# Kernel tuning notes

Hardware: AMD Instinct MI355X
Metric: run time of the kernel (lower is better)

Reference implementation:

```python
"""Bidirectional hybrid encoder trunk: DEPTH post-norm (DeepNorm) layers.

Each layer: one combined input projection of the residual stream x (B,S,D) whose
columns are partitioned among three parallel head groups, which all read the same
(post-normalised) stream:
  A) differential softmax attention, 4 heads (rotary, theta=10000), width 512
  B) FNet Fourier mixing, 4 channel groups of 64: Re(2-D DFT over (positions,
     group channels)) followed by a per-group linear map, width 256
  C) bidirectional gated linear attention (GLA, chunked), 4 heads, width 256;
     one forward and one backward scan with separate low-rank decay gates, summed
Group outputs are concatenated (512+256+256 = D) into ONE output projection, then
x <- LayerNorm(alpha*x + mixer(x)); x <- LayerNorm(alpha*x + SwiGLU(x)).
Input x: (BATCH, SEQ, D_MODEL) float32. Output: (BATCH, SEQ, D_MODEL).
"""
import math
import jax, jax.numpy as jnp
from jax import lax
import numpy as np

D_MODEL = 1024
BATCH = 8
SEQ = 2048
DEPTH = 2

DIFF_HEADS = 4
DIFF_QK_DIM = D_MODEL // 16
DIFF_V_DIM = 2 * DIFF_QK_DIM
DIFF_WIDTH = DIFF_HEADS * DIFF_V_DIM
DIFF_QK_COLS = DIFF_HEADS * 2 * DIFF_QK_DIM
Q_BLOCK = 128
ROPE_THETA = 10000.0
FOURIER_GROUPS = 4
FOURIER_GROUP_DIM = D_MODEL // 16
FOURIER_WIDTH = FOURIER_GROUPS * FOURIER_GROUP_DIM
GLA_HEADS = 4
GLA_V_DIM = D_MODEL // 16
GLA_K_DIM = GLA_V_DIM // 2
GLA_WIDTH = GLA_HEADS * GLA_V_DIM
GLA_K_COLS = GLA_HEADS * GLA_K_DIM
GLA_GATE_RANK = 16
GLA_GATE_TAU = 16.0
GLA_CHUNK = 64
IN_WIDTH = 3 * DIFF_QK_COLS + FOURIER_WIDTH + 2 * GLA_K_COLS + 2 * GLA_WIDTH + 2 * GLA_GATE_RANK
MIX_WIDTH = DIFF_WIDTH + FOURIER_WIDTH + GLA_WIDTH
FFN_HIDDEN = ((math.ceil(8 * D_MODEL / 3) + 255) // 256) * 256
DEEPNORM_ALPHA = (2 * DEPTH) ** 0.25
DEEPNORM_BETA = (8 * DEPTH) ** -0.25
LN_EPS = 1e-5


def layer_norm(x, g, b):
    xf = x.astype(jnp.float32)
    mu = jnp.mean(xf, axis=-1, keepdims=True)
    var = jnp.mean(jnp.square(xf - mu), axis=-1, keepdims=True)
    y = (xf - mu) * lax.rsqrt(var + LN_EPS)
    return (y * g.astype(jnp.float32) + b.astype(jnp.float32)).astype(x.dtype)


def rms_norm(x, g):
    xf = x.astype(jnp.float32)
    y = xf * lax.rsqrt(jnp.mean(jnp.square(xf), axis=-1, keepdims=True) + LN_EPS)
    return (y * g.astype(jnp.float32)).astype(x.dtype)


def rope_tables(seq_len, dim):
    pos = jnp.arange(seq_len, dtype=jnp.float32)
    inv_freq = ROPE_THETA ** (-jnp.arange(0, dim, 2, dtype=jnp.float32) / dim)
    ang = pos[:, None] * inv_freq[None, :]
    return jnp.cos(ang), jnp.sin(ang)


def apply_rope(t, cos, sin):
    tf = t.astype(jnp.float32)
    half = tf.shape[-1] // 2
    t1, t2 = tf[..., :half], tf[..., half:]
    c = cos[None, :, None, None, :]
    s = sin[None, :, None, None, :]
    return jnp.concatenate([t1 * c - t2 * s, t2 * c + t1 * s], axis=-1).astype(t.dtype)


def split_in_proj(h):
    sizes = (DIFF_QK_COLS, DIFF_QK_COLS, DIFF_WIDTH, FOURIER_WIDTH,
             GLA_K_COLS, GLA_K_COLS, GLA_WIDTH, GLA_WIDTH, 2 * GLA_GATE_RANK)
    idx = np.cumsum(sizes)[:-1].tolist()
    return jnp.split(h, idx, axis=-1)


def diff_attention(q, k, v, lam_params, lam_init, g, cos, sin):
    B, S, _ = q.shape
    qh = apply_rope(q.reshape(B, S, DIFF_HEADS, 2, DIFF_QK_DIM), cos, sin)
    kh = apply_rope(k.reshape(B, S, DIFF_HEADS, 2, DIFF_QK_DIM), cos, sin)
    vh = v.reshape(B, S, DIFF_HEADS, DIFF_V_DIM)
    lp = lam_params.astype(jnp.float32)
    lam = jnp.exp(jnp.sum(lp[0] * lp[1])) - jnp.exp(jnp.sum(lp[2] * lp[3])) + lam_init
    scale = DIFF_QK_DIM ** -0.5
    nb = S // Q_BLOCK
    qb = jnp.moveaxis(qh.reshape(B, nb, Q_BLOCK, DIFF_HEADS, 2, DIFF_QK_DIM), 1, 0)

    def block(qi):
        s = jnp.einsum('bqhmd,bkhmd->bhmqk', qi, kh,
                       preferred_element_type=jnp.float32) * scale
        p = jax.nn.softmax(s, axis=-1)
        a = p[:, :, 0] - lam * p[:, :, 1]
        return jnp.einsum('bhqk,bkhe->bqhe', a.astype(vh.dtype), vh)

    o = lax.map(block, qb)
    o = jnp.moveaxis(o, 0, 1).reshape(B, S, DIFF_HEADS, DIFF_V_DIM)
    o = rms_norm(o, g) * (1.0 - lam_init)
    return o.reshape(B, S, DIFF_WIDTH)


def fourier_mix(u, w):
    B, S, _ = u.shape
    uf = u.astype(jnp.float32).reshape(B, S, FOURIER_GROUPS, FOURIER_GROUP_DIM)
    z = jnp.fft.fft2(uf, axes=(1, 3), norm='ortho').real
    y = jnp.einsum('bsgc,gce->bsge', z.astype(u.dtype), w)
    return y.reshape(B, S, FOURIER_WIDTH)


def gla_causal_chunked(q, k, v, g):
    B, H, S, dk = q.shape
    dv = v.shape[-1]
    C = GLA_CHUNK
    N = S // C
    q = q.reshape(B, H, N, C, dk)
    k = k.reshape(B, H, N, C, dk)
    v = v.reshape(B, H, N, C, dv)
    b = lax.cumsum(g.reshape(B, H, N, C, dk), axis=3)
    q_t = q * jnp.exp(b)
    k_t = k * jnp.exp(-b)
    mask = jnp.tril(jnp.ones((C, C), jnp.float32))
    a = jnp.einsum('bhncd,bhned->bhnce', q_t, k_t) * mask
    o_intra = jnp.einsum('bhnce,bhnev->bhncv', a, v)
    b_last = b[:, :, :, -1:, :]
    chunk_kv = jnp.einsum('bhncd,bhncv->bhndv', k * jnp.exp(b_last - b), v)
    chunk_decay = jnp.exp(b_last[:, :, :, 0, :])

    def step(state, inp):
        dec, kv = inp
        return dec[..., None] * state + kv, state

    init = jnp.zeros((B, H, dk, dv), jnp.float32)
    _, s_prev = lax.scan(step, init, (jnp.moveaxis(chunk_decay, 2, 0),
                                      jnp.moveaxis(chunk_kv, 2, 0)))
    s_prev = jnp.moveaxis(s_prev, 0, 2)
    o_inter = jnp.einsum('bhncd,bhndv->bhncv', q_t, s_prev)
    return (o_intra + o_inter).reshape(B, H, S, dv)


def gla_bidirectional(q, k, v, r, z, w2, b2, g):
    B, S, _ = q.shape

    def heads(t, d):
        return t.astype(jnp.float32).reshape(B, S, GLA_HEADS, d).transpose(0, 2, 1, 3)

    qh = heads(q, GLA_K_DIM) * GLA_K_DIM ** -0.5
    kh = heads(k, GLA_K_DIM)
    vh = heads(v, GLA_V_DIM)
    zz = z.astype(jnp.float32).reshape(B, S, 2, GLA_GATE_RANK)
    logit = jnp.einsum('bsdr,drk->dbsk', zz, w2.astype(jnp.float32)) \
        + b2.astype(jnp.float32)[:, None, None, :]
    log_a = jax.nn.log_sigmoid(logit) / GLA_GATE_TAU
    ga_f = heads(log_a[0], GLA_K_DIM)
    ga_b = heads(log_a[1], GLA_K_DIM)
    flip = lambda t: jnp.flip(t, axis=2)
    o_f = gla_causal_chunked(qh, kh, vh, ga_f)
    o_b = flip(gla_causal_chunked(flip(qh), flip(kh), flip(vh), flip(ga_b)))
    o = (o_f + o_b).transpose(0, 2, 1, 3)
    gate = jax.nn.silu(r.astype(jnp.float32)).reshape(B, S, GLA_HEADS, GLA_V_DIM)
    o = rms_norm(o, g) * gate
    return o.reshape(B, S, GLA_WIDTH).astype(q.dtype)


def hybrid_mixer(x, w_in, lam_params, lam_init, diff_g, fourier_w, gla_w2, gla_b2,
                 gla_g, w_out, cos, sin):
    h = jnp.einsum('bsd,de->bse', x, w_in)
    dq, dk, dv, fu, gq, gk, gv, gr, gz = split_in_proj(h)
    o_diff = diff_attention(dq, dk, dv, lam_params, lam_init, diff_g, cos, sin)
    o_four = fourier_mix(fu, fourier_w)
    o_gla = gla_bidirectional(gq, gk, gv, gr, gz, gla_w2, gla_b2, gla_g)
    o = jnp.concatenate([o_diff, o_four.astype(o_diff.dtype), o_gla.astype(o_diff.dtype)], axis=-1)
    return jnp.einsum('bse,ed->bsd', o, w_out)


def swiglu_ffn(x, w_gate, w_up, w_down):
    hg = jnp.einsum('bsd,df->bsf', x, w_gate)
    hu = jnp.einsum('bsd,df->bsf', x, w_up)
    return jnp.einsum('bsf,fd->bsd', jax.nn.silu(hg) * hu, w_down)


def setup_inputs(seed: int = 0) -> dict:
    key = jax.random.key(seed)
    ks = jax.random.split(key, 16)
    f32 = jnp.float32
    nrm = lambda k, shape: jax.random.normal(k, shape, f32)
    x = nrm(ks[0], (BATCH, SEQ, D_MODEL))
    col_scale = jnp.concatenate([
        jnp.ones((2 * DIFF_QK_COLS,), f32),
        jnp.full((DIFF_WIDTH,), DEEPNORM_BETA, f32),
        jnp.ones((FOURIER_WIDTH + 2 * GLA_K_COLS,), f32),
        jnp.full((GLA_WIDTH,), DEEPNORM_BETA, f32),
        jnp.ones((GLA_WIDTH + 2 * GLA_GATE_RANK,), f32)])
    w_in = nrm(ks[1], (DEPTH, D_MODEL, IN_WIDTH)) * (D_MODEL ** -0.5) * col_scale
    diff_lambda = nrm(ks[2], (DEPTH, 4, DIFF_QK_DIM)) * 0.1
    diff_norm_g = 1.0 + 0.02 * nrm(ks[3], (DEPTH, DIFF_V_DIM))
    fourier_w = nrm(ks[4], (DEPTH, FOURIER_GROUPS, FOURIER_GROUP_DIM, FOURIER_GROUP_DIM)) \
        * (FOURIER_GROUP_DIM ** -0.5)
    gla_gate_w2 = nrm(ks[5], (DEPTH, 2, GLA_GATE_RANK, GLA_K_COLS)) * (GLA_GATE_RANK ** -0.5)
    gla_gate_b2 = 0.1 * nrm(ks[6], (DEPTH, 2, GLA_K_COLS))
    gla_norm_g = 1.0 + 0.02 * nrm(ks[7], (DEPTH, GLA_V_DIM))
    w_out = nrm(ks[8], (DEPTH, MIX_WIDTH, D_MODEL)) * (MIX_WIDTH ** -0.5) * DEEPNORM_BETA
    ln1_g = 1.0 + 0.02 * nrm(ks[9], (DEPTH, D_MODEL))
    ln1_b = 0.02 * nrm(ks[10], (DEPTH, D_MODEL))
    ffn_w_gate = nrm(ks[11], (DEPTH, D_MODEL, FFN_HIDDEN)) * (D_MODEL ** -0.5)
    ffn_w_up = nrm(ks[12], (DEPTH, D_MODEL, FFN_HIDDEN)) * (D_MODEL ** -0.5)
    ffn_w_down = nrm(ks[13], (DEPTH, FFN_HIDDEN, D_MODEL)) * (FFN_HIDDEN ** -0.5) * DEEPNORM_BETA
    ln2_g = 1.0 + 0.02 * nrm(ks[14], (DEPTH, D_MODEL))
    ln2_b = 0.02 * nrm(ks[15], (DEPTH, D_MODEL))
    return {"x": x, "w_in": w_in, "diff_lambda": diff_lambda, "diff_norm_g": diff_norm_g,
            "fourier_w": fourier_w, "gla_gate_w2": gla_gate_w2, "gla_gate_b2": gla_gate_b2,
            "gla_norm_g": gla_norm_g, "w_out": w_out, "ln1_g": ln1_g, "ln1_b": ln1_b,
            "ffn_w_gate": ffn_w_gate, "ffn_w_up": ffn_w_up, "ffn_w_down": ffn_w_down,
            "ln2_g": ln2_g, "ln2_b": ln2_b}


def reference(x, w_in, diff_lambda, diff_norm_g, fourier_w, gla_gate_w2, gla_gate_b2,
              gla_norm_g, w_out, ln1_g, ln1_b, ffn_w_gate, ffn_w_up, ffn_w_down,
              ln2_g, ln2_b):
    cos, sin = rope_tables(x.shape[1], DIFF_QK_DIM)
    for l in range(DEPTH):
        lam_init = 0.8 - 0.6 * math.exp(-0.3 * l)
        m = hybrid_mixer(x, w_in[l], diff_lambda[l], lam_init, diff_norm_g[l], fourier_w[l],
                         gla_gate_w2[l], gla_gate_b2[l], gla_norm_g[l], w_out[l], cos, sin)
        x = layer_norm(DEEPNORM_ALPHA * x + m.astype(x.dtype), ln1_g[l], ln1_b[l])
        f = swiglu_ffn(x, ffn_w_gate[l], ffn_w_up[l], ffn_w_down[l])
        x = layer_norm(DEEPNORM_ALPHA * x + f.astype(x.dtype), ln2_g[l], ln2_b[l])
    return x
```

## Files before the change

### kernel.hip

```cpp
#include <hip/hip_runtime.h>
#include <cstdint>
#include <cstdio>
#include <cmath>

typedef unsigned short bf16_t;
namespace cfg {
constexpr int B = 8, S = 2048, D = 1024, T = B * S, L = 2;
constexpr int INW = 2592, NIN = 3072, FF = 2816, NGU = 2 * FF;
constexpr float ALPHA = 1.41421356237309515f;
constexpr float EPS = 1e-5f;
constexpr float QSCALE = 0.125f * 1.4426950408889634f;
constexpr float GQSCALE = 0.17677669529663687f;
constexpr size_t MiB = 1u << 20;
constexpr size_t WS_CTL = 0;
constexpr size_t WS_VEC = 1 * MiB;
constexpr size_t V_ROPEC = WS_VEC, V_ROPES = WS_VEC + 256 * 1024, V_MF = WS_VEC + 512 * 1024;
constexpr size_t V_C1IN = WS_VEC + 768 * 1024, V_C2IN = V_C1IN + 24 * 1024, V_C1GU = V_C2IN + 24 * 1024, V_C2GU = V_C1GU + 44 * 1024;
constexpr size_t WS_WIN = 2 * MiB, WS_WOUT = 14 * MiB, WS_WGU = 18 * MiB, WS_WDN = 40 * MiB, WS_TAB = 51 * MiB;
constexpr size_t SZ_WIN = 6 * MiB, SZ_WOUT = 2 * MiB, SZ_WGU = 11 * MiB, SZ_WDN = 5632 * 1024;
constexpr size_t WS_XB = 67 * MiB;
constexpr size_t WS_Y1 = 99 * MiB, WS_Q = 99 * MiB, WS_K = 115 * MiB, WS_V = 131 * MiB, WS_XT = 147 * MiB;
constexpr size_t WS_ACT = 163 * MiB, WS_GQK = 163 * MiB, WS_GV = 171 * MiB, WS_GR = 179 * MiB, WS_GL = 187 * MiB, WS_OC = 203 * MiB, WS_OF = 235 * MiB;
constexpr size_t WS_ST1 = 251 * MiB, WS_ST2 = 253 * MiB, WS_DEC = 255 * MiB, WS_END = 256 * MiB;
}
using namespace cfg;

__device__ __forceinline__ float bf2f(bf16_t v) { return __uint_as_float((unsigned)v << 16); }
__device__ __forceinline__ bf16_t f2bf(float f) { unsigned u = __float_as_uint(f); return (bf16_t)((u + 0x7fffu + ((u >> 16) & 1u)) >> 16); }


template <int M> __device__ __forceinline__ float xadd(float v) {
    if constexpr (M == 32) { auto r = __builtin_amdgcn_permlane32_swap(__float_as_uint(v), __float_as_uint(v), false, false); return __uint_as_float(r[0]) + __uint_as_float(r[1]); }
    else return v + __int_as_float(__builtin_amdgcn_ds_swizzle(__float_as_int(v), (M << 10) | 0x1f));
}
struct RowStat { float mu, rstd; };
__device__ __forceinline__ RowStat row_stat(const float* ST, int row) {
    float s = 0.f, ss = 0.f;
    for (int i = 0; i < 8; ++i) { const float4 a = *(const float4*)(ST + (size_t)row * 32 + 4 * i); s += a.x + a.z; ss += a.y + a.w; }
    const float mu = s * (1.f / 1024.f); const float var = ss * (1.f / 1024.f) - mu * mu;
    RowStat r; r.mu = mu; r.rstd = rsqrtf(fmaxf(var, 0.f) + EPS); return r;
}
namespace pg8 {
#define PG8_LAS __attribute__((address_space(3)))
typedef unsigned short bf16_t;
typedef short bf16x8 __attribute__((ext_vector_type(8)));
typedef float f32x4 __attribute__((ext_vector_type(4)));
typedef unsigned u32x4 __attribute__((ext_vector_type(4)));
constexpr int BM = 256, BK = 64, HALF = 128, HTB = HALF * BK * 2  , STAGE_BYTES = 8 * HTB, NXCD = 8, WGM = 8;

__host__ __device__ __forceinline__ int lds_byte(int r, int c) { const int st = (r >> 4) * 2 + (c >> 5), rr = r & 15, cc = c & 31, ob = rr * 64 + cc * 2; return st * 1024 + (ob ^ (((ob >> 9) & 1) << 5)); }
__host__ __device__ __forceinline__ void stage_rc(int b, int& R, int& C) { const int st = b / 1024, sb = b % 1024, swz = sb ^ (((sb >> 9) & 1) << 5); R = (st >> 1) * 16 + swz / 64; C = (st & 1) * 32 + (swz % 64) / 2; }
__host__ __device__ __forceinline__ int perm32(int rho) { const int n = rho >> 4, i = rho & 15; return 8 * (i >> 2) + 4 * n + (i & 3); }

struct Unit { int pm, pn; };
struct Gemm { const bf16_t* A; const bf16_t* Bt; int M, N, K; };
// ... 181 lines not shown
                    } else { const float* c1 = (const float*)(ws + cfg::V_C1IN) + l * cfg::NIN + pn * 256 + cw; const float* c2 = (const float*)(ws + cfg::V_C2IN) + l * cfg::NIN + pn * 256 + cw;
                        k1[bj][n] = *(const f32x4*)(c1 + 128 * bj + 4 * n); k2[bj][n] = *(const f32x4*)(c2 + 128 * bj + 4 * n); } } }
        if constexpr (KIND == 6) {
#pragma unroll
            for (int bj = 0; bj < 2; ++bj)
#pragma unroll
                for (int n = 0; n < 2; ++n) bias[bj][n] = *(const f32x4*)(b2 + 128 * bj + cw + 4 * n); }
#pragma unroll
        for (int i = 0; i < 8; ++i) {
            const int ai = i >> 2, m = i & 3, row = row0 + 128 * ai + 16 * m, pos = row & 2047;
            if (i < 7) nxt = load_row<KIND>(row0 + 128 * ((i + 1) >> 2) + 16 * ((i + 1) & 3), invf);
            f32x4 v[2][2];
            if (st) { typedef float f32x2 __attribute__((ext_vector_type(2))); const f32x2 t2 = *(const PG8_LAS f32x2*)(rsl + 2 * (128 * ai + 64 * wr + 16 * m + fr)); RS rs; rs.a = t2[0]; rs.b = t2[1];
#pragma unroll
                for (int bj = 0; bj < 2; ++bj)
#pragma unroll
                    for (int n = 0; n < 2; ++n) v[bj][n] = rs.a * acc[ai][bj][m][n] + (rs.b * k1[bj][n] + k2[bj][n]);
            } else {
#pragma unroll
                for (int bj = 0; bj < 2; ++bj)
#pragma unroll
                    for (int n = 0; n < 2; ++n) v[bj][n] = acc[ai][bj][m][n]; }
            if constexpr (KIND == 0) {
                f32x4 a0 = v[0][0] * cur.rc[0] - v[1][0] * cur.rsn[0], a1 = v[0][1] * cur.rc[1] - v[1][1] * cur.rsn[1];
                f32x4 b0 = v[1][0] * cur.rc[0] + v[0][0] * cur.rsn[0], b1 = v[1][1] * cur.rc[1] + v[0][1] * cur.rsn[1];
                a0 = a0 * qs; a1 = a1 * qs; b0 = b0 * qs; b1 = b1 * qs;
                bf16_t* dst = (bf16_t*)(ws + (pn < 2 ? cfg::WS_Q : cfg::WS_K)) + (size_t)row * 512 + (4 * (pn & 1) + wc) * 64 + 8 * fq;
                st8(dst, a0, a1); st8(dst + 32, b0, b1);
            } else if constexpr (KIND == 1) {
                bf16_t* dst = (bf16_t*)(ws + cfg::WS_V) + (size_t)row * 512 + (pn - 4) * 256 + cw; st8(dst, v[0][0], v[0][1]); st8(dst + 128, v[1][0], v[1][1]);
            } else if constexpr (KIND == 2) {
                bf16_t* dst = (bf16_t*)(ws + cfg::WS_TAB) + (size_t)row * 512 + (pn - 6) * 256 + cw; st8(dst, v[0][0], v[0][1]); st8(dst + 128, v[1][0], v[1][1]);
            } else if constexpr (KIND == 3) {
                bf16_t* dst = (bf16_t*)(ws + cfg::WS_GQK) + (size_t)row * 256 + cw; st8(dst, v[0][0] * cfg::GQSCALE, v[0][1] * cfg::GQSCALE); st8(dst + 128, v[1][0], v[1][1]);
            } else if constexpr (KIND == 4) {
                bf16_t* dst = (bf16_t*)(ws + cfg::WS_GV) + (size_t)row * 256 + cw; st8(dst, v[0][0], v[0][1]); st8(dst + 128, v[1][0], v[1][1]);
            } else if constexpr (KIND == 5) {
                bf16_t* dst = (bf16_t*)(ws + cfg::WS_GR) + (size_t)row * 256 + cw;
#pragma unroll
                for (int bj = 0; bj < 2; ++bj) { f32x4 x0 = v[bj][0], x1 = v[bj][1];
#pragma unroll
                    for (int e = 0; e < 4; ++e) { x0[e] = fsilu(x0[e]); x1[e] = fsilu(x1[e]); } st8(dst + 128 * bj, x0, x1); }
            } else {
                float* dst = (float*)(ws + cfg::WS_GL) + (size_t)row * 256 + cw;
#pragma unroll
                for (int bj = 0; bj < 2; ++bj)
#pragma unroll
                    for (int n = 0; n < 2; ++n) { f32x4 x = v[bj][n] + bias[bj][n];
#pragma unroll
                        for (int e = 0; e < 4; ++e) x[e] = flogsig16(x[e]); *(f32x4*)(dst + 128 * bj + 4 * n) = x; }
            }
            if (i < 7) cur = nxt;
        }
    }
    __device__ __forceinline__ void operator()(const f32x4 (&acc)[2][2][4][2], const Unit& u, int wr, int wc, int fr, int fq) const {
        asm volatile("" : "+v"(fr), "+v"(fq));
        unsigned zo = 0u; asm volatile("" : "+s"(zo)); FEpiIn me = *this; me.ws = ws + zo;
        const int pn = u.pn;
        if (pn < 4) me.rows<0>(acc, u, wr, wc, fr, fq); else if (pn < 6) me.rows<1>(acc, u, wr, wc, fr, fq); else if (pn < 8) me.rows<2>(acc, u, wr, wc, fr, fq);
        else if (pn == 8) me.rows<3>(acc, u, wr, wc, fr, fq); else if (pn == 9) me.rows<4>(acc, u, wr, wc, fr, fq); else if (pn == 10) me.rows<5>(acc, u, wr, wc, fr, fq); else me.rows<6>(acc, u, wr, wc, fr, fq);
    }
};
struct FEpiRes {
    static constexpr bool PERM = true, AFTER_DRAIN = false;
    const PG8_LAS float* stprev;
    const float* g; const float* bb; bf16_t* XB; float* ST;
    struct RowLd { u32x4 xb[2]; };
    __device__ __forceinline__ RowLd load_row(int row, int col0, int fq) const {
        RowLd r; const size_t off = (size_t)row * 1024 + col0;
        r.xb[0] = *(const u32x4*)(XB + off); r.xb[1] = *(const u32x4*)(XB + off + 128);
        return r;
    }
    __device__ __forceinline__ void operator()(const f32x4 (&acc)[2][2][4][2], const Unit& u, int wr, int wc, int fr, int fq) const {
        asm volatile("" : "+v"(fr), "+v"(fq));
        const int col0 = u.pn * BM + 32 * wc + 8 * fq, row0 = u.pm * BM + 64 * wr + fr;
        f32x4 gv[2][2], bv[2][2];
        RowLd cur = load_row(row0, col0, fq), nxt;
// ... 239 lines not shown
using att::bf16x8; using att::s16x4; using att::f32x16; using att::u32x4; using att::crow; using att::cvtpk; using att::tr_read;
typedef float f32x4 __attribute__((ext_vector_type(4)));
typedef unsigned u32x2 __attribute__((ext_vector_type(2)));
#define GLAS __attribute__((address_space(3)))
constexpr int KT_STRIDE = 144;
constexpr int A_KT = 0, A_V = 36864, A_BEND = A_V + 32768;
constexpr int B_QT = 0, B_KT = 32768, B_V = 65536, B_SC = 98304;
__device__ __forceinline__ int v_st64(int k, int c) { const int kk = (k & ~0xC) | ((k & 4) << 1) | ((k & 8) >> 1); return ((kk >> 3) * 2 + (c >> 5)) * 512 + ((kk & 7) * 32 + (c & 31)) * 2; }
constexpr int v_off64(int d0, int ks, int half) { return d0 * 512 + ks * 2048 + half * 1024; }
__device__ __forceinline__ float bf2f_(unsigned short v) { return __uint_as_float((unsigned)v << 16); }
__device__ __forceinline__ void load_v_tile(const bf16_t* __restrict__ src, GLAS unsigned char* dst, int lane) {
    u32x4 tv[8];
#pragma unroll
    for (int i = 0; i < 8; ++i) { const int row = (lane >> 3) + 8 * i, ch = lane & 7; tv[i] = *(const u32x4*)(src + (size_t)row * 256 + ch * 8); }
#pragma unroll
    for (int i = 0; i < 8; ++i) { const int row = (lane >> 3) + 8 * i, ch = lane & 7; *(GLAS u32x4*)(dst + v_st64(row, ch * 8)) = tv[i]; }
}
#define GLA_PK(L, H) (bf16x8){L[0], L[1], L[2], L[3], H[0], H[1], H[2], H[3]}
#define GLA_MM4(o0, o1, vb, AF) do { \
    const s16x4 l00 = tr_read<v_off64(0, 0, 0)>(vb), h00 = tr_read<v_off64(0, 0, 1)>(vb), l01 = tr_read<v_off64(0, 1, 0)>(vb), h01 = tr_read<v_off64(0, 1, 1)>(vb); \
    const s16x4 l02 = tr_read<v_off64(0, 2, 0)>(vb), h02 = tr_read<v_off64(0, 2, 1)>(vb), l03 = tr_read<v_off64(0, 3, 0)>(vb), h03 = tr_read<v_off64(0, 3, 1)>(vb); \
    const s16x4 l10 = tr_read<v_off64(1, 0, 0)>(vb), h10 = tr_read<v_off64(1, 0, 1)>(vb), l11 = tr_read<v_off64(1, 1, 0)>(vb), h11 = tr_read<v_off64(1, 1, 1)>(vb); \
    const s16x4 l12 = tr_read<v_off64(1, 2, 0)>(vb), h12 = tr_read<v_off64(1, 2, 1)>(vb), l13 = tr_read<v_off64(1, 3, 0)>(vb), h13 = tr_read<v_off64(1, 3, 1)>(vb); \
    asm volatile("s_waitcnt lgkmcnt(0)" ::: "memory"); __builtin_amdgcn_sched_barrier(0); \
    o0 = __builtin_amdgcn_mfma_f32_32x32x16_bf16(AF(0), GLA_PK(l00, h00), o0, 0, 0, 0); o1 = __builtin_amdgcn_mfma_f32_32x32x16_bf16(AF(0), GLA_PK(l10, h10), o1, 0, 0, 0); \
    o0 = __builtin_amdgcn_mfma_f32_32x32x16_bf16(AF(1), GLA_PK(l01, h01), o0, 0, 0, 0); o1 = __builtin_amdgcn_mfma_f32_32x32x16_bf16(AF(1), GLA_PK(l11, h11), o1, 0, 0, 0); \
    o0 = __builtin_amdgcn_mfma_f32_32x32x16_bf16(AF(2), GLA_PK(l02, h02), o0, 0, 0, 0); o1 = __builtin_amdgcn_mfma_f32_32x32x16_bf16(AF(2), GLA_PK(l12, h12), o1, 0, 0, 0); \
    o0 = __builtin_amdgcn_mfma_f32_32x32x16_bf16(AF(3), GLA_PK(l03, h03), o0, 0, 0, 0); o1 = __builtin_amdgcn_mfma_f32_32x32x16_bf16(AF(3), GLA_PK(l13, h13), o1, 0, 0, 0); } while (0)
__device__ __forceinline__ bf16x8 afrag_tr(const GLAS unsigned char* row, int ks, int hi) { return *(const GLAS bf16x8*)(row + (16 * ks + 8 * hi) * 2); }

__device__ __forceinline__ void gla_a_item(int b, int h, int g, unsigned char* ws, GLAS unsigned char* lds) {
    int tid_o = threadIdx.x; asm volatile("" : "+v"(tid_o));
    const int tid = tid_o, wave = __builtin_amdgcn_readfirstlane(tid >> 6), lane = tid & 63, r32 = lane & 31, hi = lane >> 5;
    const float* GL = (const float*)(ws + cfg::WS_GL); const bf16_t* GQK = (const bf16_t*)(ws + cfg::WS_GQK); const bf16_t* GV = (const bf16_t*)(ws + cfg::WS_GV);
    float* KVC = (float*)(ws + cfg::WS_OF); float* DEC = (float*)(ws + cfg::WS_DEC);
    const size_t tok0 = (size_t)b * 2048 + g * 256;
    GLAS float* bend_s = (GLAS float*)(lds + A_BEND);
    if (wave < 4) {
        const int c = wave, dir = lane >> 5, d = lane & 31;
        const float* gl = GL + (tok0 + c * 64) * 256 + dir * 128 + h * 32 + d; const bf16_t* kp = GQK + (tok0 + c * 64) * 256 + 128 + h * 32 + d;
        GLAS unsigned char* row = lds + A_KT + ((c * 2 + dir) * 32 + d) * KT_STRIDE; float bsum = 0.f; float gA[8], gB[8]; unsigned short kA[8], kB[8];
#define GLA_LOAD(G, K, blk) do { const int t0_ = dir ? 56 - 8 * (blk) : 8 * (blk); _Pragma("unroll") for (int i = 0; i < 8; ++i) { G[i] = gl[(size_t)(t0_ + i) * 256]; K[i] = kp[(size_t)(t0_ + i) * 256]; } } while (0)
#define GLA_PROC(G, K, blk) do { const int t0_ = dir ? 56 - 8 * (blk) : 8 * (blk); float kt[8]; \
            if (dir == 0) { _Pragma("unroll") for (int i = 0; i < 8; ++i) { bsum += G[i]; kt[i] = bf2f_(K[i]) * __expf(-bsum); } } \
            else { _Pragma("unroll") for (int i = 7; i >= 0; --i) { bsum += G[i]; kt[i] = bf2f_(K[i]) * __expf(-bsum); } } \
            u32x4 w; w.x = cvtpk(kt[0], kt[1]); w.y = cvtpk(kt[2], kt[3]); w.z = cvtpk(kt[4], kt[5]); w.w = cvtpk(kt[6], kt[7]); *(GLAS u32x4*)(row + t0_ * 2) = w; } while (0)
        GLA_LOAD(gA, kA, 0);
#pragma unroll
        for (int bp = 0; bp < 4; ++bp) { GLA_LOAD(gB, kB, 2 * bp + 1); GLA_PROC(gA, kA, 2 * bp); if (bp < 3) GLA_LOAD(gA, kA, 2 * bp + 2); GLA_PROC(gB, kB, 2 * bp + 1); }
#undef GLA_LOAD
#undef GLA_PROC
        bend_s[(c * 2 + dir) * 32 + d] = bsum;
        DEC[((size_t)((b * 4 + h) * 32 + g * 4 + c) * 2 + dir) * 32 + d] = __expf(bsum);
    } else { const int c = wave - 4; load_v_tile(GV + (tok0 + c * 64) * 256 + h * 64, lds + A_V + c * 8192, lane); }
    __syncthreads();
    {
        const int c = wave >> 1, dir = wave & 1; f32x16 o0 = {}, o1 = {};
        const int vb = (int)(unsigned)(uintptr_t)(lds + A_V + c * 8192) + att::v_rd_base(lane);
        const GLAS unsigned char* arow = lds + A_KT + ((c * 2 + dir) * 32 + r32) * KT_STRIDE;
#define GLA_AF(ks) afrag_tr(arow, ks, hi)
        GLA_MM4(o0, o1, vb, GLA_AF);
#undef GLA_AF
        float* dst = KVC + ((size_t)((b * 4 + h) * 32 + g * 4 + c) * 2 + dir) * 2048 + r32;
#pragma unroll
        for (int r = 0; r < 16; ++r) { const int d = crow(r, hi); const float sc = __expf(bend_s[(c * 2 + dir) * 32 + d]); dst[d * 64] = o0[r] * sc; dst[d * 64 + 32] = o1[r] * sc; }
    }
    __syncthreads();
}

__device__ __forceinline__ void gla_b_item(int b, int h, int g, unsigned char* ws, const float* __restrict__ gng, bf16_t* __restrict__ OC, GLAS unsigned char* lds) {
    int tid_o = threadIdx.x; asm volatile("" : "+v"(tid_o));
    const int tid = tid_o, wave = __builtin_amdgcn_readfirstlane(tid >> 6), lane = tid & 63, r32 = lane & 31, hi = lane >> 5;
    const float* GL = (const float*)(ws + cfg::WS_GL); const bf16_t* GQK = (const bf16_t*)(ws + cfg::WS_GQK); const bf16_t* GV = (const bf16_t*)(ws + cfg::WS_GV); const bf16_t* GR = (const bf16_t*)(ws + cfg::WS_GR);
    const float* KVC = (const float*)(ws + cfg::WS_OF) + (size_t)((b * 4 + h) * 32) * 2 * 2048; const float* DEC = (const float*)(ws + cfg::WS_DEC) + (size_t)((b * 4 + h) * 32) * 2 * 32;
    const size_t tok0 = (size_t)b * 2048 + g * 256;
    if (wave < 4) {
        const int c = wave, dir = lane >> 5, d = lane & 31;
        const float* gl = GL + (tok0 + c * 64) * 256 + dir * 128 + h * 32 + d; const bf16_t* qp = GQK + (tok0 + c * 64) * 256 + h * 32 + d;
        GLAS unsigned short* qt = (GLAS unsigned short*)(lds + B_QT + c * 8192) + dir * 32 + d;
        GLAS unsigned short* kt = (GLAS unsigned short*)(lds + B_KT + c * 8192 + dir * 4096) + d;
        float bsum = 0.f; float gA[8], gB[8]; unsigned short qA[8], kA[8], qB[8], kB[8];
#define GLB_LOAD(G, Q, K, blk) do { const int t0_ = dir ? 56 - 8 * (blk) : 8 * (blk); _Pragma("unroll") for (int i = 0; i < 8; ++i) { G[i] = gl[(size_t)(t0_ + i) * 256]; Q[i] = qp[(size_t)(t0_ + i) * 256]; K[i] = qp[(size_t)(t0_ + i) * 256 + 128]; } } while (0)
#define GLB_PROC(G, Q, K, blk) do { const int t0_ = dir ? 56 - 8 * (blk) : 8 * (blk); _Pragma("unroll") for (int ii = 0; ii < 8; ++ii) { \
            const float gi = dir ? G[7 - ii] : G[ii], qi = bf2f_(dir ? Q[7 - ii] : Q[ii]), ki = bf2f_(dir ? K[7 - ii] : K[ii]); const int tt = t0_ + (dir ? 7 - ii : ii); \
            bsum += gi; const float e = __expf(bsum), ei = __expf(-bsum); \
            qt[tt * 64] = (unsigned short)(cvtpk(qi * e, 0.f) & 0xffffu); kt[tt * 32] = (unsigned short)(cvtpk(ki * ei, 0.f) & 0xffffu); } } while (0)
        GLB_LOAD(gA, qA, kA, 0);
#pragma unroll
        for (int bp = 0; bp < 4; ++bp) { GLB_LOAD(gB, qB, kB, 2 * bp + 1); GLB_PROC(gA, qA, kA, 2 * bp); if (bp < 3) GLB_LOAD(gA, qA, kA, 2 * bp + 2); GLB_PROC(gB, qB, kB, 2 * bp + 1); }
#undef GLB_LOAD
#undef GLB_PROC
    } else {
        const int c = wave - 4; load_v_tile(GV + (tok0 + c * 64) * 256 + h * 64, lds + B_V + c * 8192, lane);
        const int t2 = tid - 256, d = t2 >> 3, v8 = (t2 & 7) * 8;
        const float* kvp = KVC + d * 64 + v8; const float* dcp = DEC + d;
        f32x4 own[4][2][2]; float dow[4][2];
#pragma unroll
        for (int c4 = 0; c4 < 4; ++c4)
#pragma unroll
            for (int dr = 0; dr < 2; ++dr) { const int n = 4 * g + c4; own[c4][dr][0] = *(const f32x4*)(kvp + (size_t)(n * 2 + dr) * 2048); own[c4][dr][1] = *(const f32x4*)(kvp + (size_t)(n * 2 + dr) * 2048 + 4); dow[c4][dr] = dcp[(n * 2 + dr) * 32]; }
        f32x4 Sf0 = {0.f, 0.f, 0.f, 0.f}, Sf1 = Sf0, Sb0 = Sf0, Sb1 = Sf0;
#pragma unroll 8
        for (int n = 0; n < 4 * g; ++n) { const float dc = dcp[(n * 2) * 32]; Sf0 = dc * Sf0 + *(const f32x4*)(kvp + (size_t)(n * 2) * 2048); Sf1 = dc * Sf1 + *(const f32x4*)(kvp + (size_t)(n * 2) * 2048 + 4); }
#pragma unroll 8
        for (int n = 31; n >= 4 * g + 4; --n) { const float dc = dcp[(n * 2 + 1) * 32]; Sb0 = dc * Sb0 + *(const f32x4*)(kvp + (size_t)(n * 2 + 1) * 2048); Sb1 = dc * Sb1 + *(const f32x4*)(kvp + (size_t)(n * 2 + 1) * 2048 + 4); }
#pragma unroll
        for (int c4 = 0; c4 < 4; ++c4) { u32x4 w; w.x = cvtpk(Sf0[0], Sf0[1]); w.y = cvtpk(Sf0[2], Sf0[3]); w.z = cvtpk(Sf1[0], Sf1[1]); w.w = cvtpk(Sf1[2], Sf1[3]);
// ... 382 lines not shown
    __syncthreads(); } while (0)

enum { PH_PRO = 0, PH_IN = 1, PH_ATT = 2, PH_MIXB = 3, PH_OUT = 4, PH_GU = 5, PH_DN = 6, PH_FIN = 13, N_PHASES = 14 };
struct MArgs { const float* in[16]; float* out; unsigned char* ws; int ph_lo, ph_hi, li, pad; };

__global__ void __launch_bounds__(NWAVES * 64, 2) mk_fwd(MArgs a) {
    extern __shared__ __attribute__((aligned(128))) unsigned char lds[];
    LAS unsigned char* ldsl = (LAS unsigned char*)lds;
    volatile LAS unsigned* MISC = (volatile LAS unsigned*)(ldsl + MISC_OFF);
    const int tid = threadIdx.x;
    const int G = gridDim.x, bx = blockIdx.x, vcu = (G % 8 == 0) ? (bx % 8) * (G / 8) + bx / 8 : bx;
    unsigned char* ws = a.ws;
    for (int u = tid; u < (LDS_BYTES - LDSCTL_OFF) / 4; u += NWAVES * 64) ((LAS unsigned*)(ldsl + LDSCTL_OFF))[u] = 0u;
    __syncthreads();
    XcdBarrier bar; bar.bar = (unsigned*)(ws + WS_CTL) + CW_BAR + a.li * XCD_BAR_WORDS; bar.x = 0; bar.st = nullptr; bar.total = (unsigned)G;
    if (a.ph_hi - a.ph_lo > 1) bar = xcd_barrier_post((unsigned*)(ws + WS_CTL) + CW_BAR + a.li * XCD_BAR_WORDS, MISC + 8, (unsigned)G);
    const bool grp_ok = (G % 8 == 0) && (a.ph_hi - a.ph_lo > 1);
    XcdBarrier gbar = bar;
    if (grp_ok) gbar = xcd_barrier_post((unsigned*)(ws + WS_CTL) + CW_GBAR + (bx & 7) * GBAR_STRIDE, MISC + 10, (unsigned)(G / 8));
    const int G0 = G, bx0 = bx, vcu0 = vcu; unsigned char* const ws0 = ws;
    for (int ph = a.ph_lo; ph < a.ph_hi; ++ph) {
        int G = G0, bx = bx0, vcu = vcu0; unsigned zo = 0u; asm volatile("" : "+s"(G), "+s"(bx), "+s"(vcu), "+s"(zo)); unsigned char* ws = ws0 + zo;
        const int l = (ph >= 1 && ph <= 12) ? (ph - 1) / 6 : 0;
        const int kind = (ph == 0) ? PH_PRO : (ph == PH_FIN ? PH_FIN : 1 + (ph - 1) % 6);
        if (kind == PH_PRO) {
            { pro::Inputs pin{a.in[0], a.in[1], a.in[4], a.in[5], a.in[8], a.in[9], a.in[10], a.in[11], a.in[12], a.in[13], a.in[14], a.in[15]}; pro::prologue(ws, pin, ldsl + RING_OFF, vcu, G); }
        } else if (kind == PH_IN) {
            pg8::Gemm g{(const bf16_t*)(ws + WS_XB), (const bf16_t*)(ws + WS_WIN + l * SZ_WIN), T, NIN, D}; pg8::StaticOrder S; S.init(T, NIN, G, bx);
            if (l) FILL_RSL((const float*)(ws + WS_ST2));
            pg8::FEpiIn E{ws, a.in[6] + l * 256, l, (const LAS float*)(ldsl + RSL_OFF)};
            pg8::gemm_phase<pg8::FEpiIn, pg8::StaticOrder, true, true>(ldsl + RING_OFF, g, S, E);
        } else if (kind == PH_ATT) {
            for (int i = 0; i < 2; ++i) { const int idx = vcu * 2 + i; if (idx >= 512) break; const int bh = idx >> 4, qb = idx & 15;
                att::attn_unit(bh >> 2, bh & 3, qb, (const bf16_t*)(ws + WS_Q), (const bf16_t*)(ws + WS_K), (const bf16_t*)(ws + WS_V), (bf16_t*)(ws + WS_OC), a.in[2] + l * 256, a.in[3] + l * 128, l, (char*)lds + RING_OFF); }
            for (int i = 0; i < 2; ++i) { const int it = vcu * 2 + i; if (it >= 512) break;
                                fft::stage1_item(it >> 6, it & 63, (const bf16_t*)(ws + WS_TAB), (bf16_t*)(ws + WS_XT), ldsl + RING_OFF); }

            if (vcu < 256) gla::gla_a_item(vcu >> 5, (vcu >> 3) & 3, vcu & 7, ws, ldsl + RING_OFF);
        } else if (kind == PH_MIXB) {
            if (vcu < 256) fft::stage2_item(vcu >> 5, vcu & 31, (const bf16_t*)(ws + WS_XT), (bf16_t*)(ws + WS_OC), ldsl + RING_OFF);
            if (vcu < 256) gla::gla_b_item(vcu >> 5, (vcu >> 3) & 3, vcu & 7, ws, a.in[7] + l * 64, (bf16_t*)(ws + WS_OC), ldsl + RING_OFF);
        } else if (kind == PH_OUT) {
            pg8::Gemm g{(const bf16_t*)(ws + WS_OC), (const bf16_t*)(ws + WS_WOUT + l * SZ_WOUT), T, D, D}; pg8::StaticOrder S; S.init(T, D, G, bx);
            if (l) FILL_RSL((const float*)(ws + WS_ST2));
            pg8::FEpiRes E{l ? (const LAS float*)(ldsl + RSL_OFF) : (const LAS float*)nullptr, a.in[14] + (l ? l - 1 : 0) * 1024, a.in[15] + (l ? l - 1 : 0) * 1024, (bf16_t*)(ws + WS_XB), (float*)(ws + WS_ST1)};
            pg8::gemm_phase<pg8::FEpiRes, pg8::StaticOrder, true, true>(ldsl + RING_OFF, g, S, E);
        } else if (kind == PH_GU) {
            pg8::Gemm g{(const bf16_t*)(ws + WS_XB), (const bf16_t*)(ws + WS_WGU + l * SZ_WGU), T, NGU, D}; pg8::StaticOrder S; S.init(T, NGU, G, bx);
            FILL_RSL((const float*)(ws + WS_ST1));
            pg8::FEpiGU E{(const LAS float*)(ldsl + RSL_OFF), (const float*)(ws + V_C1GU) + l * NGU, (const float*)(ws + V_C2GU) + l * NGU, (bf16_t*)(ws + WS_ACT)};
            pg8::gemm_phase<pg8::FEpiGU, pg8::StaticOrder, true, true>(ldsl + RING_OFF, g, S, E);
        } else if (kind == PH_DN) {
            pg8::Gemm g{(const bf16_t*)(ws + WS_ACT), (const bf16_t*)(ws + WS_WDN + l * SZ_WDN), T, D, FF}; pg8::StaticOrder S; S.init(T, D, G, bx);
            FILL_RSL((const float*)(ws + WS_ST1));
            pg8::FEpiRes E{(const LAS float*)(ldsl + RSL_OFF), a.in[9] + l * 1024, a.in[10] + l * 1024, (bf16_t*)(ws + WS_XB), (float*)(ws + WS_ST2)};
            pg8::gemm_phase<pg8::FEpiRes, pg8::StaticOrder, true, true>(ldsl + RING_OFF, g, S, E);
        } else if (kind == PH_FIN) {
            const float* g2 = a.in[14] + 1024; const float* b2v = a.in[15] + 1024; const float* ST2 = (const float*)(ws + WS_ST2); const bf16_t* XB = (const bf16_t*)(ws + WS_XB); float* Y2 = a.out;
            int tid_f = threadIdx.x; asm volatile("" : "+v"(tid_f)); const int lane = tid_f & 63, wave = __builtin_amdgcn_readfirstlane(tid_f >> 6);
            typedef float f32x4 __attribute__((ext_vector_type(4))); typedef unsigned u32x2 __attribute__((ext_vector_type(2)));
            f32x4 gg[4], bq[4];
#pragma unroll
            for (int j = 0; j < 4; ++j) { gg[j] = *((const f32x4*)g2 + lane + 64 * j); bq[j] = *((const f32x4*)b2v + lane + 64 * j); }
            for (int row = vcu * NWAVES + wave; row < T; row += G * NWAVES) { const RowStat rs = row_stat(ST2, row);
                const u32x2* xr = (const u32x2*)(XB + (size_t)row * 1024) + lane; f32x4* yr = (f32x4*)(Y2 + (size_t)row * 1024) + lane;
#pragma unroll
                for (int j = 0; j < 4; ++j) { const u32x2 w = xr[64 * j]; const f32x4 v = {__uint_as_float(w.x << 16), __uint_as_float(w.x & 0xffff0000u), __uint_as_float(w.y << 16), __uint_as_float(w.y & 0xffff0000u)};
                    yr[64 * j] = (v - rs.mu) * rs.rstd * gg[j] + bq[j]; } }
        }
        if (ph + 1 < a.ph_hi) { const bool local = grp_ok && (kind == PH_IN || kind == PH_ATT || kind == PH_MIXB || kind == PH_GU); if (local) xcd_barrier(gbar); else xcd_barrier(bar); }
    }
}

static void launch_frame(const MArgs& base, int lo, int hi, int grid, hipStream_t stream, int li = 0) {
    MArgs a = base; a.ph_lo = lo; a.ph_hi = hi; a.li = li;
    hipLaunchKernelGGL(mk_fwd, dim3(grid), dim3(NWAVES * 64), LDS_BYTES, stream, a);
}
extern "C" void kernel_launch(void* const* d_in, const int* in_sizes, int n_in, void* d_out, int out_size, void* d_ws, size_t ws_size, hipStream_t stream) {
    static int grid = 0;
    if (grid == 0) {
        if (n_in != 16 || in_sizes[0] != T * D || out_size != T * D || ws_size < WS_END) { fprintf(stderr, "kernel_launch: unexpected shapes (n_in %d, in0 %d, out %d, ws %zu)\n", n_in, n_in > 0 ? in_sizes[0] : -1, out_size, ws_size); grid = -1; return; }
        int dev = 0, cus = 0, per_cu = 0;
        if (hipGetDevice(&dev) != hipSuccess || hipDeviceGetAttribute(&cus, hipDeviceAttributeMultiprocessorCount, dev) != hipSuccess) { grid = -1; return; }
        if (hipFuncSetAttribute((const void*)mk_fwd, hipFuncAttributeMaxDynamicSharedMemorySize, LDS_BYTES) != hipSuccess) { fprintf(stderr, "kernel_launch: hipFuncSetAttribute failed\n"); grid = -1; return; }
        if (hipOccupancyMaxActiveBlocksPerMultiprocessor(&per_cu, (const void*)mk_fwd, NWAVES * 64, LDS_BYTES) != hipSuccess || per_cu < 1) { fprintf(stderr, "kernel_launch: occupancy query says %d workgroups per CU\n", per_cu); per_cu = 1; }
        (void)hipGetLastError();
        grid = cus;
        if (grid != 256) { fprintf(stderr, "kernel_launch: this kernel's work split is built for the 256 CUs of an MI355X, found %d; nothing launched\n", cus); grid = -1; return; }
    }
    if (grid < 0) return;
    const float* x = (const float*)d_in[0]; const float* w_in = (const float*)d_in[1]; const float* dlam = (const float*)d_in[2]; const float* dng = (const float*)d_in[3];
    const float* fw = (const float*)d_in[4]; const float* gw2 = (const float*)d_in[5]; const float* gb2 = (const float*)d_in[6]; const float* gng = (const float*)d_in[7];
    const float* w_out = (const float*)d_in[8]; const float* ln1g = (const float*)d_in[9]; const float* ln1b = (const float*)d_in[10];
    const float* wg = (const float*)d_in[11]; const float* wu = (const float*)d_in[12]; const float* wd = (const float*)d_in[13]; const float* ln2g = (const float*)d_in[14]; const float* ln2b = (const float*)d_in[15];
    char* ws = (char*)d_ws;
    float* ropec = (float*)(ws + V_ROPEC); float* ropes = (float*)(ws + V_ROPES); float* MF = (float*)(ws + V_MF);
    float* c1in = (float*)(ws + V_C1IN); float* c2in = (float*)(ws + V_C2IN); float* c1gu = (float*)(ws + V_C1GU); float* c2gu = (float*)(ws + V_C2GU);
    bf16_t* TAB = (bf16_t*)(ws + WS_TAB); bf16_t* XB = (bf16_t*)(ws + WS_XB);
    bf16_t* Q = (bf16_t*)(ws + WS_Q); bf16_t* K = (bf16_t*)(ws + WS_K); bf16_t* V = (bf16_t*)(ws + WS_V);
    bf16_t* GQK = (bf16_t*)(ws + WS_GQK); bf16_t* GV = (bf16_t*)(ws + WS_GV); bf16_t* GR = (bf16_t*)(ws + WS_GR); float* GL = (float*)(ws + WS_GL);
    bf16_t* OC = (bf16_t*)(ws + WS_OC); float* OF = (float*)(ws + WS_OF);
    (void)hipMemsetAsync(ws + WS_CTL, 0, CTL_ZERO_BYTES, stream);
    MArgs base{}; for (int i = 0; i < 16; ++i) base.in[i] = (const float*)d_in[i]; base.out = (float*)d_out; base.ws = (unsigned char*)d_ws;
// ... 3 lines not shown
```

Baseline: 1.222 ms.

## Place per-batch intermediate buffers in XCD-local strides and use group barriers everywhere

```diff
diff --git a/kernel.hip b/kernel.hip
--- a/kernel.hip
+++ b/kernel.hip
@@ -21,6 +21,8 @@
 constexpr size_t WS_XB = 67 * MiB;
 constexpr size_t WS_Y1 = 99 * MiB, WS_Q = 99 * MiB, WS_K = 115 * MiB, WS_V = 131 * MiB, WS_XT = 147 * MiB;
 constexpr size_t WS_ACT = 163 * MiB, WS_GQK = 163 * MiB, WS_GV = 171 * MiB, WS_GR = 179 * MiB, WS_GL = 187 * MiB, WS_OC = 203 * MiB, WS_OF = 235 * MiB;
+constexpr size_t WSB_GQK = WS_ACT, WSB_GV = WS_ACT + 1 * MiB, WSB_GR = WS_ACT + 2 * MiB, WSB_GL = WS_ACT + 3 * MiB, WSB_OC = WS_ACT + 5 * MiB, WSB_OF = WS_ACT + 9 * MiB;
+constexpr size_t DLT_GQK = 10 * MiB, DLT_GV = 10 * MiB, DLT_GR = 10 * MiB, DLT_GL = 9 * MiB, DLT_OC = 7 * MiB, DLT_OF = 9 * MiB;
 constexpr size_t WS_ST1 = 251 * MiB, WS_ST2 = 253 * MiB, WS_DEC = 255 * MiB, WS_END = 256 * MiB;
 }
 using namespace cfg;
@@ -268,17 +270,17 @@
             } else if constexpr (KIND == 2) {
                 bf16_t* dst = (bf16_t*)(ws + cfg::WS_TAB) + (size_t)row * 512 + (pn - 6) * 256 + cw; st8(dst, v[0][0], v[0][1]); st8(dst + 128, v[1][0], v[1][1]);
             } else if constexpr (KIND == 3) {
-                bf16_t* dst = (bf16_t*)(ws + cfg::WS_GQK) + (size_t)row * 256 + cw; st8(dst, v[0][0] * cfg::GQSCALE, v[0][1] * cfg::GQSCALE); st8(dst + 128, v[1][0], v[1][1]);
+                bf16_t* dst = (bf16_t*)(ws + cfg::WSB_GQK + (size_t)(u.pm >> 3) * cfg::DLT_GQK) + (size_t)row * 256 + cw; st8(dst, v[0][0] * cfg::GQSCALE, v[0][1] * cfg::GQSCALE); st8(dst + 128, v[1][0], v[1][1]);
             } else if constexpr (KIND == 4) {
-                bf16_t* dst = (bf16_t*)(ws + cfg::WS_GV) + (size_t)row * 256 + cw; st8(dst, v[0][0], v[0][1]); st8(dst + 128, v[1][0], v[1][1]);
+                bf16_t* dst = (bf16_t*)(ws + cfg::WSB_GV + (size_t)(u.pm >> 3) * cfg::DLT_GV) + (size_t)row * 256 + cw; st8(dst, v[0][0], v[0][1]); st8(dst + 128, v[1][0], v[1][1]);
             } else if constexpr (KIND == 5) {
-                bf16_t* dst = (bf16_t*)(ws + cfg::WS_GR) + (size_t)row * 256 + cw;
+                bf16_t* dst = (bf16_t*)(ws + cfg::WSB_GR + (size_t)(u.pm >> 3) * cfg::DLT_GR) + (size_t)row * 256 + cw;
 #pragma unroll
                 for (int bj = 0; bj < 2; ++bj) { f32x4 x0 = v[bj][0], x1 = v[bj][1];
 #pragma unroll
                     for (int e = 0; e < 4; ++e) { x0[e] = fsilu(x0[e]); x1[e] = fsilu(x1[e]); } st8(dst + 128 * bj, x0, x1); }
             } else {
-                float* dst = (float*)(ws + cfg::WS_GL) + (size_t)row * 256 + cw;
+                float* dst = (float*)(ws + cfg::WSB_GL + (size_t)(u.pm >> 3) * cfg::DLT_GL) + (size_t)row * 256 + cw;
 #pragma unroll
                 for (int bj = 0; bj < 2; ++bj)
 #pragma unroll
@@ -584,8 +586,8 @@
 __device__ __forceinline__ void gla_a_item(int b, int h, int g, unsigned char* ws, GLAS unsigned char* lds) {
     int tid_o = threadIdx.x; asm volatile("" : "+v"(tid_o));
     const int tid = tid_o, wave = __builtin_amdgcn_readfirstlane(tid >> 6), lane = tid & 63, r32 = lane & 31, hi = lane >> 5;
-    const float* GL = (const float*)(ws + cfg::WS_GL); const bf16_t* GQK = (const bf16_t*)(ws + cfg::WS_GQK); const bf16_t* GV = (const bf16_t*)(ws + cfg::WS_GV);
-    float* KVC = (float*)(ws + cfg::WS_OF); float* DEC = (float*)(ws + cfg::WS_DEC);
+    const float* GL = (const float*)(ws + cfg::WSB_GL + (size_t)b * cfg::DLT_GL); const bf16_t* GQK = (const bf16_t*)(ws + cfg::WSB_GQK + (size_t)b * cfg::DLT_GQK); const bf16_t* GV = (const bf16_t*)(ws + cfg::WSB_GV + (size_t)b * cfg::DLT_GV);
+    float* KVC = (float*)(ws + cfg::WSB_OF + (size_t)b * cfg::DLT_OF); float* DEC = (float*)(ws + cfg::WS_DEC);
     const size_t tok0 = (size_t)b * 2048 + g * 256;
     GLAS float* bend_s = (GLAS float*)(lds + A_BEND);
     if (wave < 4) {
@@ -623,8 +625,8 @@
 __device__ __forceinline__ void gla_b_item(int b, int h, int g, unsigned char* ws, const float* __restrict__ gng, bf16_t* __restrict__ OC, GLAS unsigned char* lds) {
     int tid_o = threadIdx.x; asm volatile("" : "+v"(tid_o));
     const int tid = tid_o, wave = __builtin_amdgcn_readfirstlane(tid >> 6), lane = tid & 63, r32 = lane & 31, hi = lane >> 5;
-    const float* GL = (const float*)(ws + cfg::WS_GL); const bf16_t* GQK = (const bf16_t*)(ws + cfg::WS_GQK); const bf16_t* GV = (const bf16_t*)(ws + cfg::WS_GV); const bf16_t* GR = (const bf16_t*)(ws + cfg::WS_GR);
-    const float* KVC = (const float*)(ws + cfg::WS_OF) + (size_t)((b * 4 + h) * 32) * 2 * 2048; const float* DEC = (const float*)(ws + cfg::WS_DEC) + (size_t)((b * 4 + h) * 32) * 2 * 32;
+    const float* GL = (const float*)(ws + cfg::WSB_GL + (size_t)b * cfg::DLT_GL); const bf16_t* GQK = (const bf16_t*)(ws + cfg::WSB_GQK + (size_t)b * cfg::DLT_GQK); const bf16_t* GV = (const bf16_t*)(ws + cfg::WSB_GV + (size_t)b * cfg::DLT_GV); const bf16_t* GR = (const bf16_t*)(ws + cfg::WSB_GR + (size_t)b * cfg::DLT_GR);
+    const float* KVC = (const float*)(ws + cfg::WSB_OF + (size_t)b * cfg::DLT_OF) + (size_t)((b * 4 + h) * 32) * 2 * 2048; const float* DEC = (const float*)(ws + cfg::WS_DEC) + (size_t)((b * 4 + h) * 32) * 2 * 32;
     const size_t tok0 = (size_t)b * 2048 + g * 256;
     if (wave < 4) {
         const int c = wave, dir = lane >> 5, d = lane & 31;
@@ -1073,16 +1075,16 @@
             pg8::gemm_phase<pg8::FEpiIn, pg8::StaticOrder, true, true>(ldsl + RING_OFF, g, S, E);
         } else if (kind == PH_ATT) {
             for (int i = 0; i < 2; ++i) { const int idx = vcu * 2 + i; if (idx >= 512) break; const int bh = idx >> 4, qb = idx & 15;
-                att::attn_unit(bh >> 2, bh & 3, qb, (const bf16_t*)(ws + WS_Q), (const bf16_t*)(ws + WS_K), (const bf16_t*)(ws + WS_V), (bf16_t*)(ws + WS_OC), a.in[2] + l * 256, a.in[3] + l * 128, l, (char*)lds + RING_OFF); }
+                att::attn_unit(bh >> 2, bh & 3, qb, (const bf16_t*)(ws + WS_Q), (const bf16_t*)(ws + WS_K), (const bf16_t*)(ws + WS_V), (bf16_t*)(ws + WSB_OC + (size_t)(bh >> 2) * DLT_OC), a.in[2] + l * 256, a.in[3] + l * 128, l, (char*)lds + RING_OFF); }
             for (int i = 0; i < 2; ++i) { const int it = vcu * 2 + i; if (it >= 512) break;
                                 fft::stage1_item(it >> 6, it & 63, (const bf16_t*)(ws + WS_TAB), (bf16_t*)(ws + WS_XT), ldsl + RING_OFF); }
 
             if (vcu < 256) gla::gla_a_item(vcu >> 5, (vcu >> 3) & 3, vcu & 7, ws, ldsl + RING_OFF);
         } else if (kind == PH_MIXB) {
-            if (vcu < 256) fft::stage2_item(vcu >> 5, vcu & 31, (const bf16_t*)(ws + WS_XT), (bf16_t*)(ws + WS_OC), ldsl + RING_OFF);
-            if (vcu < 256) gla::gla_b_item(vcu >> 5, (vcu >> 3) & 3, vcu & 7, ws, a.in[7] + l * 64, (bf16_t*)(ws + WS_OC), ldsl + RING_OFF);
+            if (vcu < 256) fft::stage2_item(vcu >> 5, vcu & 31, (const bf16_t*)(ws + WS_XT), (bf16_t*)(ws + WSB_OC + (size_t)(vcu >> 5) * DLT_OC), ldsl + RING_OFF);
+            if (vcu < 256) gla::gla_b_item(vcu >> 5, (vcu >> 3) & 3, vcu & 7, ws, a.in[7] + l * 64, (bf16_t*)(ws + WSB_OC + (size_t)(vcu >> 5) * DLT_OC), ldsl + RING_OFF);
         } else if (kind == PH_OUT) {
-            pg8::Gemm g{(const bf16_t*)(ws + WS_OC), (const bf16_t*)(ws + WS_WOUT + l * SZ_WOUT), T, D, D}; pg8::StaticOrder S; S.init(T, D, G, bx);
+            pg8::Gemm g{(const bf16_t*)(ws + WSB_OC + (size_t)(bx & 7) * DLT_OC), (const bf16_t*)(ws + WS_WOUT + l * SZ_WOUT), T, D, D}; pg8::StaticOrder S; S.init(T, D, G, bx);
             if (l) FILL_RSL((const float*)(ws + WS_ST2));
             pg8::FEpiRes E{l ? (const LAS float*)(ldsl + RSL_OFF) : (const LAS float*)nullptr, a.in[14] + (l ? l - 1 : 0) * 1024, a.in[15] + (l ? l - 1 : 0) * 1024, (bf16_t*)(ws + WS_XB), (float*)(ws + WS_ST1)};
             pg8::gemm_phase<pg8::FEpiRes, pg8::StaticOrder, true, true>(ldsl + RING_OFF, g, S, E);
@@ -1103,13 +1105,15 @@
             f32x4 gg[4], bq[4];
 #pragma unroll
             for (int j = 0; j < 4; ++j) { gg[j] = *((const f32x4*)g2 + lane + 64 * j); bq[j] = *((const f32x4*)b2v + lane + 64 * j); }
-            for (int row = vcu * NWAVES + wave; row < T; row += G * NWAVES) { const RowStat rs = row_stat(ST2, row);
+            const bool grp_rows = (G % 8 == 0) && (S % ((G / 8) * NWAVES) == 0);
+            const int r_first = grp_rows ? (bx & 7) * S + (bx >> 3) * NWAVES + wave : vcu * NWAVES + wave, r_step = grp_rows ? (G / 8) * NWAVES : G * NWAVES, r_end = grp_rows ? (bx & 7) * S + S : T;
+            for (int row = r_first; row < r_end; row += r_step) { const RowStat rs = row_stat(ST2, row);
                 const u32x2* xr = (const u32x2*)(XB + (size_t)row * 1024) + lane; f32x4* yr = (f32x4*)(Y2 + (size_t)row * 1024) + lane;
 #pragma unroll
                 for (int j = 0; j < 4; ++j) { const u32x2 w = xr[64 * j]; const f32x4 v = {__uint_as_float(w.x << 16), __uint_as_float(w.x & 0xffff0000u), __uint_as_float(w.y << 16), __uint_as_float(w.y & 0xffff0000u)};
                     yr[64 * j] = (v - rs.mu) * rs.rstd * gg[j] + bq[j]; } }
         }
-        if (ph + 1 < a.ph_hi) { const bool local = grp_ok && (kind == PH_IN || kind == PH_ATT || kind == PH_MIXB || kind == PH_GU); if (local) xcd_barrier(gbar); else xcd_barrier(bar); }
+        if (ph + 1 < a.ph_hi) { const bool local = grp_ok && kind != PH_PRO; if (local) xcd_barrier(gbar); else xcd_barrier(bar); }
     }
 }
 
```

New measurement: 1.213 ms. No clear change (-0.8%).
